# Kernel optimization log

Hardware: AMD Instinct MI355X
Metric: run time of the kernel (lower is better)

## Reference

```python
import math
import jax
import jax.numpy as jnp
from jax import lax

D_MODEL = 1024
BATCH = 2
SEQ = 8192
DEPTH = 4

GRID_W = 64
CTX_LEN = 256
HEAD_DIM = 64
A_HEADS = 4
B_HEADS = 8
B_KV = 2
C_HEADS = 8
C_KV = 2
WINDOW = 128
QBLK = 128
D_FF = 4 * D_MODEL
ROPE_THETA = 10000.0
EPS = 1e-6
SUBLN_EPS = 1e-5

A_W = A_HEADS * 2 * HEAD_DIM
B_W = B_HEADS * HEAD_DIM
C_W = C_HEADS * HEAD_DIM
MIX_W = A_W + B_W + C_W
B_KW = B_KV * HEAD_DIM
C_KW = C_KV * HEAD_DIM
IN_SIZES = (A_W, A_W, A_W, B_W, B_KW, B_KW, C_W, C_KW, C_KW, 3 * D_MODEL)
IN_SPLITS = tuple(sum(IN_SIZES[:i + 1]) for i in range(len(IN_SIZES) - 1))
IN_W = sum(IN_SIZES)


def rms_norm(x, gain, eps=EPS):
    x32 = x.astype(jnp.float32)
    y = x32 * lax.rsqrt(jnp.mean(jnp.square(x32), axis=-1, keepdims=True) + eps)
    return (y * gain.astype(jnp.float32)).astype(x.dtype)


def modulate(x, gain, shift, scale):
    return rms_norm(x, gain) * (1 + scale) + shift


def axial_tables(rows):
    row = jnp.repeat(jnp.arange(rows, dtype=jnp.int32), GRID_W).astype(jnp.float32)
    col = jnp.tile(jnp.arange(GRID_W, dtype=jnp.int32), rows).astype(jnp.float32)
    half = HEAD_DIM // 2
    inv_freq = jnp.power(ROPE_THETA, -jnp.arange(0, half, 2, dtype=jnp.float32) / half)
    ang_r = row[:, None] * inv_freq[None, :]
    ang_c = col[:, None] * inv_freq[None, :]
    return (jnp.cos(ang_r)[None, :, None, :], jnp.sin(ang_r)[None, :, None, :],
            jnp.cos(ang_c)[None, :, None, :], jnp.sin(ang_c)[None, :, None, :])


def _rot(x, cos, sin):
    x1, x2 = jnp.split(x, 2, axis=-1)
    return jnp.concatenate([x1 * cos - x2 * sin, x2 * cos + x1 * sin], axis=-1)


def rope_2d(x, tabs):
    cos_r, sin_r, cos_c, sin_c = tabs
    xr, xc = jnp.split(x.astype(jnp.float32), 2, axis=-1)
    return jnp.concatenate([_rot(xr, cos_r, sin_r), _rot(xc, cos_c, sin_c)], axis=-1).astype(x.dtype)


def rope_pairs(x, tabs):
    b, n, h, m, d = x.shape
    return rope_2d(x.reshape(b, n, h * m, d), tabs).reshape(b, n, h, m, d)


def split_proj(p):
    b, n, _ = p.shape
    qa, ka, va, qb, kb, vb, qc, kc, vc, gt = jnp.split(p, IN_SPLITS, axis=-1)
    return (qa.reshape(b, n, A_HEADS, 2, HEAD_DIM), ka.reshape(b, n, A_HEADS, 2, HEAD_DIM),
            va.reshape(b, n, A_HEADS, 2 * HEAD_DIM),
            qb.reshape(b, n, B_HEADS, HEAD_DIM), kb.reshape(b, n, B_KV, HEAD_DIM), vb.reshape(b, n, B_KV, HEAD_DIM),
            qc.reshape(b, n, C_HEADS, HEAD_DIM), kc.reshape(b, n, C_KV, HEAD_DIM), vc.reshape(b, n, C_KV, HEAD_DIM),
            gt)


def gqa_attend(q, k, v, sink=None):
    b, sq, h, d = q.shape
    kvh = k.shape[2]
    g = h // kvh
    nblk = sq // QBLK
    scale = d ** -0.5
    qb = q.reshape(b, nblk, QBLK, kvh, g, d).transpose(1, 0, 2, 3, 4, 5)

    def block(qi):
        s = jnp.einsum('bqngd,bknd->bngqk', qi, k, preferred_element_type=jnp.float32) * scale
        if sink is None:
            p = jax.nn.softmax(s, axis=-1)
        else:
            sk = sink.astype(jnp.float32).reshape(1, kvh, g, 1, 1)
            m = jnp.maximum(jnp.max(s, axis=-1, keepdims=True), sk)
            e = jnp.exp(s - m)
            p = e / (jnp.sum(e, axis=-1, keepdims=True) + jnp.exp(sk - m))
        return jnp.einsum('bngqk,bkne->bqnge', p.astype(v.dtype), v)

    o = lax.map(block, qb)
    return o.transpose(1, 0, 2, 3, 4, 5).reshape(b, sq, h, v.shape[-1])


def diff_attend(q, k, v, lam):
    b, sq, h, _, d = q.shape
    nblk = sq // QBLK
    scale = d ** -0.5
    qb = q.reshape(b, nblk, QBLK, h, 2, d).transpose(1, 0, 2, 3, 4, 5)

    def block(qi):
        s = jnp.einsum('bqhmd,bkhmd->bhmqk', qi, k, preferred_element_type=jnp.float32) * scale
        p = jax.nn.softmax(s, axis=-1)
        pd = p[:, :, 0] - lam * p[:, :, 1]
        return jnp.einsum('bhqk,bkhe->bqhe', pd.astype(v.dtype), v)

    o = lax.map(block, qb)
    return o.transpose(1, 0, 2, 3, 4).reshape(b, sq, h, v.shape[-1])


def window_attend(q, k, v, kc, vc, sink):
    b, s, h, d = q.shape
    kvh = k.shape[2]
    g = h // kvh
    nblk = s // QBLK
    scale = d ** -0.5

    def band(t):
        tp = jnp.pad(t, ((0, 0), (QBLK, QBLK), (0, 0), (0, 0))).reshape(b, nblk + 2, QBLK, kvh, t.shape[-1])
        return jnp.concatenate([tp[:, :-2], tp[:, 1:-1], tp[:, 2:]], axis=2)

    kband, vband = band(k), band(v)
    qb = q.reshape(b, nblk, QBLK, kvh, g, d)
    s_loc = jnp.einsum('bjqngd,bjknd->bjngqk', qb, kband, preferred_element_type=jnp.float32) * scale
    s_ctx = jnp.einsum('bjqngd,bknd->bjngqk', qb, kc, preferred_element_type=jnp.float32) * scale
    blk = jnp.arange(nblk, dtype=jnp.int32)[:, None, None]
    qpos = blk * QBLK + jnp.arange(QBLK, dtype=jnp.int32)[None, :, None]
    kpos = (blk - 1) * QBLK + jnp.arange(3 * QBLK, dtype=jnp.int32)[None, None, :]
    valid = (jnp.abs(kpos - qpos) <= WINDOW) & (kpos >= 0) & (kpos < s)
    s_loc = jnp.where(valid[None, :, None, None], s_loc, -jnp.inf)
    sk = sink.astype(jnp.float32).reshape(1, 1, kvh, g, 1, 1)
    m = jnp.maximum(jnp.maximum(jnp.max(s_loc, axis=-1, keepdims=True), jnp.max(s_ctx, axis=-1, keepdims=True)), sk)
    e_loc = jnp.exp(s_loc - m)
    e_ctx = jnp.exp(s_ctx - m)
    denom = jnp.sum(e_loc, axis=-1, keepdims=True) + jnp.sum(e_ctx, axis=-1, keepdims=True) + jnp.exp(sk - m)
    o = (jnp.einsum('bjngqk,bjkne->bjqnge', (e_loc / denom).astype(v.dtype), vband)
         + jnp.einsum('bjngqk,bkne->bjqnge', (e_ctx / denom).astype(v.dtype), vc))
    return o.reshape(b, s, h, v.shape[-1])


def diff_post(o, g_subln, lam_init):
    b, n = o.shape[:2]
    return (rms_norm(o, g_subln, SUBLN_EPS) * (1.0 - lam_init)).reshape(b, n, A_W)


def flat_heads(o):
    b, n = o.shape[:2]
    return o.reshape(b, n, -1)


def merge_branches(oa, ob, oc, gt, w_branch, w_out):
    ga, gb, gc = jnp.split(jax.nn.sigmoid(gt), 3, axis=-1)
    z = (ga * (oa @ w_branch[:A_W]) + gb * (ob @ w_branch[A_W:A_W + B_W])
         + gc * (oc @ w_branch[A_W + B_W:]))
    return z @ w_out


def sq_relu_mlp(h, w1, w2):
    return jnp.square(jax.nn.relu(h @ w1)) @ w2


def setup_inputs(seed: int = 0) -> dict:
    key = jax.random.key(seed)
    ks = jax.random.split(key, 24)
    f32 = jnp.float32
    L = DEPTH

    def nrm(k, shape, scale):
        return jax.random.normal(k, shape, f32) * scale

    return {
        'x': nrm(ks[0], (BATCH, SEQ, D_MODEL), 1.0),
        'c': nrm(ks[1], (BATCH, D_MODEL), 1.0),
        'ctx': nrm(ks[2], (BATCH, CTX_LEN, D_MODEL), 1.0),
        'c_ctx': nrm(ks[3], (D_MODEL,), 1.0),
        'w_ada': nrm(ks[4], (L, D_MODEL, 6 * D_MODEL), 0.5 * D_MODEL ** -0.5),
        'b_ada': nrm(ks[5], (L, 6 * D_MODEL), 0.01),
        'g_pre_mix': 1.0 + nrm(ks[6], (L, D_MODEL), 0.02),
        'g_post_mix': 1.0 + nrm(ks[7], (L, D_MODEL), 0.02),
        'g_pre_ff': 1.0 + nrm(ks[8], (L, D_MODEL), 0.02),
        'g_post_ff': 1.0 + nrm(ks[9], (L, D_MODEL), 0.02),
        'w_in': nrm(ks[10], (L, D_MODEL, IN_W), D_MODEL ** -0.5),
        'g_qnorm': 1.0 + nrm(ks[11], (L, HEAD_DIM), 0.02),
        'g_knorm': 1.0 + nrm(ks[12], (L, HEAD_DIM), 0.02),
        'lam_q1': nrm(ks[13], (L, HEAD_DIM), 0.1),
        'lam_k1': nrm(ks[14], (L, HEAD_DIM), 0.1),
        'lam_q2': nrm(ks[15], (L, HEAD_DIM), 0.1),
        'lam_k2': nrm(ks[16], (L, HEAD_DIM), 0.1),
        'g_subln': 1.0 + nrm(ks[17], (L, 2 * HEAD_DIM), 0.02),
        'sink': nrm(ks[18], (L, C_HEADS), 0.5),
        'w_branch': nrm(ks[19], (L, MIX_W, D_MODEL), A_W ** -0.5),
        'w_out': nrm(ks[20], (L, D_MODEL, D_MODEL), D_MODEL ** -0.5),
        'w_ff1': nrm(ks[21], (L, D_MODEL, D_FF), D_MODEL ** -0.5),
        'w_ff2': nrm(ks[22], (L, D_FF, D_MODEL), D_FF ** -0.5),
    }


def reference(x, c, ctx, c_ctx, w_ada, b_ada, g_pre_mix, g_post_mix, g_pre_ff, g_post_ff, w_in, g_qnorm, g_knorm,
              lam_q1, lam_k1, lam_q2, lam_k2, g_subln, sink, w_branch, w_out, w_ff1, w_ff2):
    n_tok = x.shape[1]
    rows = n_tok // GRID_W
    tabs = axial_tables(rows)
    y = ctx
    silu_c = jax.nn.silu(c)
    silu_cc = jax.nn.silu(c_ctx)
    for l in range(DEPTH):
        lam_init = 0.8 - 0.6 * math.exp(-0.3 * l)
        lam = (jnp.exp(jnp.sum(lam_q1[l].astype(jnp.float32) * lam_k1[l].astype(jnp.float32)))
               - jnp.exp(jnp.sum(lam_q2[l].astype(jnp.float32) * lam_k2[l].astype(jnp.float32))) + lam_init)
        sh1, sc1, gm1, sh2, sc2, gm2 = jnp.split((silu_c @ w_ada[l] + b_ada[l])[:, None, :], 6, axis=-1)
        csh1, csc1, cgm1, csh2, csc2, cgm2 = jnp.split((silu_cc @ w_ada[l] + b_ada[l])[None, None, :], 6, axis=-1)

        qa_x, ka_x, va_x, qb_x, kb_x, vb_x, qc_x, kc_x, vc_x, gt_x = split_proj(
            modulate(x, g_pre_mix[l], sh1, sc1) @ w_in[l])
        qa_y, ka_y, va_y, qb_y, kb_y, vb_y, qc_y, kc_y, vc_y, gt_y = split_proj(
            modulate(y, g_pre_mix[l], csh1, csc1) @ w_in[l])
        qa_x = rope_pairs(qa_x, tabs)
        ka_x = rope_pairs(ka_x, tabs)
        qb_x = rope_2d(rms_norm(qb_x, g_qnorm[l]), tabs)
        kb_x = rope_2d(rms_norm(kb_x, g_knorm[l]), tabs)
        kb_y = rms_norm(kb_y, g_knorm[l])
        qc_x = rope_2d(qc_x, tabs)
        kc_x = rope_2d(kc_x, tabs)

        oa_x = diff_attend(qa_x, jnp.concatenate([ka_x, ka_y], axis=1), jnp.concatenate([va_x, va_y], axis=1), lam)
        ob_x = gqa_attend(qb_x, jnp.concatenate([kb_x, kb_y], axis=1), jnp.concatenate([vb_x, vb_y], axis=1))
        oc_x = window_attend(qc_x, kc_x, vc_x, kc_y, vc_y, sink[l])
        mix_x = merge_branches(diff_post(oa_x, g_subln[l], lam_init), flat_heads(ob_x), flat_heads(oc_x),
                               gt_x, w_branch[l], w_out[l])
        x = x + gm1 * rms_norm(mix_x, g_post_mix[l])
        x = x + gm2 * rms_norm(sq_relu_mlp(modulate(x, g_pre_ff[l], sh2, sc2), w_ff1[l], w_ff2[l]), g_post_ff[l])

        if l < DEPTH - 1:
            qb_y = rms_norm(qb_y, g_qnorm[l])
            oa_y = diff_attend(qa_y, ka_y, va_y, lam)
            ob_y = gqa_attend(qb_y, kb_y, vb_y)
            oc_y = gqa_attend(qc_y, kc_y, vc_y, sink[l])
            mix_y = merge_branches(diff_post(oa_y, g_subln[l], lam_init), flat_heads(ob_y), flat_heads(oc_y),
                                   gt_y, w_branch[l], w_out[l])
            y = y + cgm1 * rms_norm(mix_y, g_post_mix[l])
            y = y + cgm2 * rms_norm(sq_relu_mlp(modulate(y, g_pre_ff[l], csh2, csc2), w_ff1[l], w_ff2[l]),
                                    g_post_ff[l])
    return x
```

## Files before the change

### kernel.hip

```cpp
#include <hip/hip_runtime.h>
#include <hip/hip_cooperative_groups.h>
#include <cstdio>
#include <cstdint>
namespace cg = cooperative_groups;
namespace pg8 {
#define PG8_LAS __attribute__((address_space(3)))
typedef unsigned short bf16_t;
typedef short bf16x8 __attribute__((ext_vector_type(8)));
typedef float f32x4 __attribute__((ext_vector_type(4)));
typedef unsigned u32x4 __attribute__((ext_vector_type(4)));
constexpr int BM = 256, BK = 64, HALF = 128, HTB = HALF * BK * 2  , STAGE_BYTES = 8 * HTB, NXCD = 8, WGM = 8;

__host__ __device__ __forceinline__ int lds_byte(int r, int c) { const int st = (r >> 4) * 2 + (c >> 5), rr = r & 15, cc = c & 31, ob = rr * 64 + cc * 2; return st * 1024 + (ob ^ (((ob >> 9) & 1) << 5)); }
__host__ __device__ __forceinline__ void stage_rc(int b, int& R, int& C) { const int st = b / 1024, sb = b % 1024, swz = sb ^ (((sb >> 9) & 1) << 5); R = (st >> 1) * 16 + swz / 64; C = (st & 1) * 32 + (swz % 64) / 2; }
__host__ __device__ __forceinline__ int perm32(int rho) { const int n = rho >> 4, i = rho & 15; return 8 * (i >> 2) + 4 * n + (i & 3); }

struct Unit { int pm, pn, koff, nt; };
struct Gemm { const bf16_t* A; const bf16_t* Bt; int M, N, K; };

struct StaticOrder {
    int nM, nN, nwg, G, c;
    __host__ __device__ void init(int M, int N, int G_, int c_) { nM = M / BM; nN = N / BM; nwg = nM * nN; G = G_; c = c_; }
    __host__ __device__ bool next(int i, Unit& u) const {
        const long L = (long)i * G + c; if (L >= nwg) return false;
// ... 328 lines not shown
#pragma unroll
                for (int bj = 0; bj < 2; ++bj)
#pragma unroll
                    for (int n = 0; n < 2; ++n) *(f32x4*)(rowp + 128 * bj + 16 * n) = acc[ai][bj][m][n];
            }
    }
};
struct CtxSplitOrder {
    pg8::StaticOrder S; int G, c, nl, ksplit, klen, npieces;
    __device__ void init(int N, int K, int G_, int c_, bool with_ctx) { S.init(ML, N, G_, c_); G = G_; c = c_; const int nwg = (ML / 256) * (N / 256); nl = c < nwg ? (nwg - c + G - 1) / G : 0;
        ksplit = 8; klen = K / 8; npieces = with_ctx ? (MC / 256) * (N / 256) * ksplit : 0; }
    __device__ bool next(int i, pg8::Unit& u) const {
        if (i < nl) return S.next(i, u);
        const int q = (i - nl) * G + c; if (q >= npieces) return false;
        const int tile = q / ksplit, kc = q % ksplit; u.pm = ML / 256 + (tile >> 2); u.pn = tile & 3; u.koff = kc * klen; u.nt = klen / 64; return true;
    }
    __device__ __forceinline__ void a_ready(const pg8::Unit&) const {}
    __device__ __forceinline__ void done(const pg8::Unit&) const {}
};
struct EpiF32Split {
    static constexpr bool PERM = false, AFTER_DRAIN = false;
    float* T; float* TC; int klen;
    __device__ __forceinline__ void operator()(const f32x4 (&acc)[2][2][4][2], const pg8::Unit& u, int wr, int wc, int fr, int fq) const {
        const int col0 = u.pn * 256 + wc * 32 + 4 * fq;
        if (u.pm < ML / 256) {
            const int row0 = u.pm * 256 + wr * 64 + fr;
#pragma unroll
            for (int ai = 0; ai < 2; ++ai)
#pragma unroll
                for (int m = 0; m < 4; ++m) {
                    float* rowp = T + (size_t)(row0 + ai * 128 + m * 16) * DM + col0;
#pragma unroll
                    for (int bj = 0; bj < 2; ++bj)
#pragma unroll
                        for (int n = 0; n < 2; ++n) *(f32x4*)(rowp + 128 * bj + 16 * n) = acc[ai][bj][m][n];
                }
        } else {
            const int row0 = (u.pm - ML / 256) * 256 + wr * 64 + fr;
#pragma unroll
            for (int ai = 0; ai < 2; ++ai)
#pragma unroll
                for (int m = 0; m < 4; ++m) {
                    float* rowp = TC + ((size_t)(u.koff / klen) * MC + row0 + ai * 128 + m * 16) * DM + col0;
#pragma unroll
                    for (int bj = 0; bj < 2; ++bj)
#pragma unroll
                        for (int n = 0; n < 2; ++n) *(f32x4*)(rowp + 128 * bj + 16 * n) = acc[ai][bj][m][n];
                }
        }
    }
};
struct EpiSqRelu {
    static constexpr bool PERM = true, AFTER_DRAIN = false;
    bf16_t* U; int ldc;
    __device__ __forceinline__ void operator()(const f32x4 (&acc)[2][2][4][2], const pg8::Unit& u, int wr, int wc, int fr, int fq) const {
        const int row0 = u.pm * 256 + wr * 64 + fr, col0 = u.pn * 256 + wc * 32 + 8 * fq;
#pragma unroll
        for (int ai = 0; ai < 2; ++ai)
#pragma unroll
            for (int m = 0; m < 4; ++m) {
                bf16_t* rowp = U + (size_t)(row0 + ai * 128 + m * 16) * ldc + col0;
#pragma unroll
                for (int bj = 0; bj < 2; ++bj) {
                    f32x4 v0 = acc[ai][bj][m][0], v1 = acc[ai][bj][m][1];
#pragma unroll
                    for (int j = 0; j < 4; ++j) { const float a = fmaxf(v0[j], 0.f), c = fmaxf(v1[j], 0.f); v0[j] = a * a; v1[j] = c * c; }
                    u32x4 w; w.x = cvtpk(v0[0], v0[1]); w.y = cvtpk(v0[2], v0[3]); w.z = cvtpk(v1[0], v1[1]); w.w = cvtpk(v1[2], v1[3]);
                    *(u32x4*)(rowp + 128 * bj) = w;
                }
            }
    }
};

constexpr int KP = 72, VP = 72;
constexpr int KBUFB = 64 * KP * 2, VBUFB = 128 * VP * 2, ABUFB = KBUFB + VBUFB;

template <int DV>
__device__ __forceinline__ void attn_pass(f32x16 (&o)[DV / 32], const bf16_t* qrow, const bf16_t* Kb, int kpitch, const bf16_t* Vtb,
                                          int s0a, int s0b, int s1a, int s1b, bool has_sink, float m_init, float l_init, bool win, int qpos, int qw0, LAS unsigned char* lds) {
    const int tid = otid(), lane = tid & 63, r32 = lane & 31, hi = lane >> 5;
    bf16x8 qf[4];
#pragma unroll
    for (int d0 = 0; d0 < 4; ++d0) qf[d0] = *(const bf16x8*)(qrow + 16 * d0 + 8 * hi);
#pragma unroll
    for (int i = 0; i < DV / 32; ++i)
#pragma unroll
        for (int r = 0; r < 16; ++r) o[i][r] = 0.f;
    float mref = has_sink ? m_init : 0.f, lrun = l_init;
    bool first = !has_sink;
    f32x16 negm;
#pragma unroll
    for (int r = 0; r < 16; ++r) negm[r] = -mref;
    const int n0 = (s0b - s0a) >> 6, nt = n0 + ((s1b - s1a) >> 6);
    const int lrow = tid >> 3, lch = tid & 7;
    const bf16_t* kg = Kb + (size_t)lrow * kpitch + lch * 8;
    const bf16_t* vg = Vtb + (size_t)lrow * NKV + lch * 8;
    const int prow = (lrow & ~12) | ((lrow & 4) << 1) | ((lrow & 8) >> 1);
    const unsigned kst = (unsigned)((prow * KP + lch * 8) * 2), vst = (unsigned)(KBUFB + (lrow * VP + lch * 8) * 2);
    u32x4 kr, vr0, vr1;
    {
        const int k0 = (0 < n0) ? s0a : s1a;
        kr = *(const u32x4*)(kg + (size_t)k0 * kpitch); vr0 = *(const u32x4*)(vg + k0);
        if (DV == 128) vr1 = *(const u32x4*)(vg + (size_t)64 * NKV + k0);
        *(LAS u32x4*)(lds + kst) = kr;
        *(LAS u32x4*)(lds + vst) = vr0;
        if (DV == 128) *(LAS u32x4*)(lds + vst + 64 * VP * 2) = vr1;
    }
    asm volatile("" : "+v"(qf[0]), "+v"(qf[1]), "+v"(qf[2]), "+v"(qf[3]));
    __syncthreads();
    for (int t = 0; t < nt; ++t) {
        const int k0 = (t < n0) ? (s0a + (t << 6)) : (s1a + ((t - n0) << 6));
        const bool more = (t + 1 < nt);
        if (more) {
            const int k1 = (t + 1 < n0) ? (s0a + ((t + 1) << 6)) : (s1a + ((t + 1 - n0) << 6));
            kr = *(const u32x4*)(kg + (size_t)k1 * kpitch); vr0 = *(const u32x4*)(vg + k1);
            if (DV == 128) vr1 = *(const u32x4*)(vg + (size_t)64 * NKV + k1);
        }
        const LAS unsigned char* Kl = lds + (t & 1) * ABUFB;
        const LAS unsigned char* Vl = Kl + KBUFB;
        const bool masked = win && (t < n0);
        const bool skip = masked && ((k0 + 63 < qw0 - 128) || (k0 > qw0 + 31 + 128));
        if (!skip) {
            f32x16 p0, p1;
            {
                bf16x8 kf[8];
#pragma unroll
                for (int d0 = 0; d0 < 4; ++d0) {
                    kf[2 * d0] = *(const LAS bf16x8*)(Kl + (r32 * KP + 16 * d0 + 8 * hi) * 2);
                    kf[2 * d0 + 1] = *(const LAS bf16x8*)(Kl + ((32 + r32) * KP + 16 * d0 + 8 * hi) * 2);
                }
                __builtin_amdgcn_sched_barrier(0);
                p0 = __builtin_amdgcn_mfma_f32_32x32x16_bf16(kf[0], qf[0], negm, 0, 0, 0); p1 = __builtin_amdgcn_mfma_f32_32x32x16_bf16(kf[1], qf[0], negm, 0, 0, 0);
#pragma unroll
                for (int d0 = 1; d0 < 4; ++d0) { p0 = __builtin_amdgcn_mfma_f32_32x32x16_bf16(kf[2 * d0], qf[d0], p0, 0, 0, 0); p1 = __builtin_amdgcn_mfma_f32_32x32x16_bf16(kf[2 * d0 + 1], qf[d0], p1, 0, 0, 0); }
                __builtin_amdgcn_sched_barrier(0);
            }
            bf16x8 vfa[8];
#pragma unroll
            for (int db = 0; db < 2; ++db)
#pragma unroll
                for (int c = 0; c < 4; ++c) vfa[db * 4 + c] = *(const LAS bf16x8*)(Vl + ((32 * db + r32) * VP + 16 * c + 8 * hi) * 2);
            if (masked) {
#pragma unroll
                for (int r = 0; r < 16; ++r) {
                    const int kv = k0 + 16 * (r >> 3) + 8 * hi + 4 * ((r >> 2) & 1) + (r & 3);
                    int d0 = kv - qpos; d0 = d0 < 0 ? -d0 : d0; int d1 = kv + 32 - qpos; d1 = d1 < 0 ? -d1 : d1;
                    if (d0 > 128) p0[r] = -1e30f;
                    if (d1 > 128) p1[r] = -1e30f;
                }
            }
#define MX3(a, b, c) __builtin_fmaxf(__builtin_fmaxf((a), (b)), (c))
            float ma = MX3(p0[0], p0[1], p1[0]), mb = MX3(p0[2], p0[3], p1[1]); ma = MX3(ma, p1[2], p1[3]);
#pragma unroll
            for (int r = 4; r < 16; r += 4) { ma = MX3(ma, p0[r], p0[r + 1]); mb = MX3(mb, p0[r + 2], p0[r + 3]); ma = MX3(ma, p1[r], p1[r + 1]); mb = MX3(mb, p1[r + 2], p1[r + 3]); }
#undef MX3
            float mx = fmaxf(ma, mb);
            mx = fmaxf(mx, __shfl_xor(mx, 32));
            if (first || __any(mx > 8.f)) {
                const float dl = first ? mx : fmaxf(mx, 0.f);
                const float alpha = first ? 1.f : __builtin_amdgcn_exp2f(-dl);
                mref += dl; lrun *= alpha;
#pragma unroll
                for (int r = 0; r < 16; ++r) { p0[r] -= dl; p1[r] -= dl; negm[r] = -mref; }
#pragma unroll
                for (int i = 0; i < DV / 32; ++i)
#pragma unroll
                    for (int r = 0; r < 16; ++r) o[i][r] *= alpha;
                first = false;
            }
            float rs0 = 0.f, rs1 = 0.f;
#pragma unroll
            for (int r = 0; r < 16; ++r) { p0[r] = __builtin_amdgcn_exp2f(p0[r]); p1[r] = __builtin_amdgcn_exp2f(p1[r]); rs0 += p0[r]; rs1 += p1[r]; }
            lrun += rs0 + rs1;
            bf16x8 pk[4];
            { u32x4 w;
              w.x = cvtpk(p0[0], p0[1]); w.y = cvtpk(p0[2], p0[3]); w.z = cvtpk(p0[4], p0[5]); w.w = cvtpk(p0[6], p0[7]); pk[0] = __builtin_bit_cast(bf16x8, w);
              w.x = cvtpk(p0[8], p0[9]); w.y = cvtpk(p0[10], p0[11]); w.z = cvtpk(p0[12], p0[13]); w.w = cvtpk(p0[14], p0[15]); pk[1] = __builtin_bit_cast(bf16x8, w);
              w.x = cvtpk(p1[0], p1[1]); w.y = cvtpk(p1[2], p1[3]); w.z = cvtpk(p1[4], p1[5]); w.w = cvtpk(p1[6], p1[7]); pk[2] = __builtin_bit_cast(bf16x8, w);
              w.x = cvtpk(p1[8], p1[9]); w.y = cvtpk(p1[10], p1[11]); w.z = cvtpk(p1[12], p1[13]); w.w = cvtpk(p1[14], p1[15]); pk[3] = __builtin_bit_cast(bf16x8, w); }
            __builtin_amdgcn_sched_barrier(0);
            if (DV == 128) {
                bf16x8 vfb[8];
#pragma unroll
                for (int db = 2; db < 4; ++db)
#pragma unroll
                    for (int c = 0; c < 4; ++c) vfb[(db - 2) * 4 + c] = *(const LAS bf16x8*)(Vl + ((32 * db + r32) * VP + 16 * c + 8 * hi) * 2);
#pragma unroll
                for (int db = 0; db < 2; ++db)
#pragma unroll
                    for (int c = 0; c < 4; ++c) {
                        o[db] = __builtin_amdgcn_mfma_f32_32x32x16_bf16(vfa[db * 4 + c], pk[c], o[db], 0, 0, 0);
                    }
                __builtin_amdgcn_sched_barrier(0);
#pragma unroll
                for (int db = 2; db < DV / 32; ++db)
#pragma unroll
                    for (int c = 0; c < 4; ++c) {
                        o[db] = __builtin_amdgcn_mfma_f32_32x32x16_bf16(vfb[(db - 2) * 4 + c], pk[c], o[db], 0, 0, 0);
                    }
            } else {
#pragma unroll
                for (int db = 0; db < 2; ++db)
#pragma unroll
                    for (int c = 0; c < 4; ++c) {
                        o[db] = __builtin_amdgcn_mfma_f32_32x32x16_bf16(vfa[db * 4 + c], pk[c], o[db], 0, 0, 0);
                    }
            }
            __builtin_amdgcn_sched_barrier(0);
        }
        if (more) {
            const unsigned bo = ((t + 1) & 1) * ABUFB;
            *(LAS u32x4*)(lds + bo + kst) = kr;
            *(LAS u32x4*)(lds + bo + vst) = vr0;
            if (DV == 128) *(LAS u32x4*)(lds + bo + vst + 64 * VP * 2) = vr1;
        }
        __syncthreads();
    }
    const float lt = lrun + __shfl_xor(lrun, 32);
    const float inv = 1.f / lt;
#pragma unroll
    for (int i = 0; i < DV / 32; ++i)
#pragma unroll
        for (int r = 0; r < 16; ++r) o[i][r] *= inv;
}

__device__ __forceinline__ void attn_pass2(f32x16 (&o)[2][2], const bf16_t* qrow0  , const bf16_t* Kb, const bf16_t* Vtb,
                                           int s0a, int s0b, int s1a, int s1b, bool has_sink, float m_init0, float m_init1, float l_init, bool win, int qpos, int qw0, LAS unsigned char* lds) {
    const int tid = otid(), lane = tid & 63, r32 = lane & 31, hi = lane >> 5;
    constexpr int kpitch = 128;
    bf16x8 qf[2][4];
#pragma unroll
    for (int rb = 0; rb < 2; ++rb)
#pragma unroll
        for (int d0 = 0; d0 < 4; ++d0) qf[rb][d0] = *(const bf16x8*)(qrow0 + 64 * rb + 16 * d0 + 8 * hi);
#pragma unroll
    for (int rb = 0; rb < 2; ++rb)
#pragma unroll
        for (int i = 0; i < 2; ++i)
#pragma unroll
            for (int r = 0; r < 16; ++r) o[rb][i][r] = 0.f;
    float mref[2] = {has_sink ? m_init0 : 0.f, has_sink ? m_init1 : 0.f}, lrun[2] = {l_init, l_init};
    bool first = !has_sink;
    const int n0 = (s0b - s0a) >> 6, nt = n0 + ((s1b - s1a) >> 6);
#define LANE_ADDR() const int tl_ = otid(); const int lrow = tl_ >> 3, lch = tl_ & 7; const bf16_t* kg = Kb + (size_t)lrow * kpitch + lch * 8; const bf16_t* vg = Vtb + (size_t)lrow * NKV + lch * 8; \
        const int prow_ = (lrow & ~12) | ((lrow & 4) << 1) | ((lrow & 8) >> 1); \
        const unsigned kst = (unsigned)((prow_ * KP + lch * 8) * 2), vst = (unsigned)(KBUFB + (lrow * VP + lch * 8) * 2)
#define TILE_K0(t) (((t) < n0) ? (s0a + ((t) << 6)) : (s1a + (((t) - n0) << 6)))
    u32x4 kr, vr0;
    { LANE_ADDR(); const int k0 = TILE_K0(0); kr = *(const u32x4*)(kg + (size_t)k0 * kpitch); vr0 = *(const u32x4*)(vg + k0);
      *(LAS u32x4*)(lds + kst) = kr; *(LAS u32x4*)(lds + vst) = vr0; }
    asm volatile("" : "+v"(qf[0][0]), "+v"(qf[0][1]), "+v"(qf[0][2]), "+v"(qf[0][3]), "+v"(qf[1][0]), "+v"(qf[1][1]), "+v"(qf[1][2]), "+v"(qf[1][3]));
    __syncthreads();
    for (int t = 0; t < nt; ++t) {
        const int k0 = TILE_K0(t);
        const bool more = (t + 1 < nt);
        if (more) { LANE_ADDR(); const int k1 = TILE_K0(t + 1); kr = *(const u32x4*)(kg + (size_t)k1 * kpitch); vr0 = *(const u32x4*)(vg + k1); }
        const LAS unsigned char* Kl = lds + (t & 1) * ABUFB;
        const LAS unsigned char* Vl = Kl + KBUFB;
        const bool masked = win && (t < n0);
        const bool skip = masked && ((k0 + 63 < qw0 - 128) || (k0 > qw0 + 31 + 128));
        if (!skip) {
            f32x16 p[2][2];
            {
                const f32x16 z = {0.f, 0.f, 0.f, 0.f, 0.f, 0.f, 0.f, 0.f, 0.f, 0.f, 0.f, 0.f, 0.f, 0.f, 0.f, 0.f};
#pragma unroll
                for (int g = 0; g < 2; ++g) {
                    bf16x8 kf[4];
#pragma unroll
                    for (int d = 0; d < 2; ++d) {
                        kf[2 * d] = *(const LAS bf16x8*)(Kl + (r32 * KP + 16 * (2 * g + d) + 8 * hi) * 2);
                        kf[2 * d + 1] = *(const LAS bf16x8*)(Kl + ((32 + r32) * KP + 16 * (2 * g + d) + 8 * hi) * 2);
                    }
                    __builtin_amdgcn_sched_barrier(0);
#pragma unroll
                    for (int rb = 0; rb < 2; ++rb)
#pragma unroll
                        for (int d = 0; d < 2; ++d) {
                            if (g == 0 && d == 0) { p[rb][0] = __builtin_amdgcn_mfma_f32_32x32x16_bf16(kf[0], qf[rb][0], z, 0, 0, 0); p[rb][1] = __builtin_amdgcn_mfma_f32_32x32x16_bf16(kf[1], qf[rb][0], z, 0, 0, 0); }
                            else { p[rb][0] = __builtin_amdgcn_mfma_f32_32x32x16_bf16(kf[2 * d], qf[rb][2 * g + d], p[rb][0], 0, 0, 0); p[rb][1] = __builtin_amdgcn_mfma_f32_32x32x16_bf16(kf[2 * d + 1], qf[rb][2 * g + d], p[rb][1], 0, 0, 0); }
                        }
                    __builtin_amdgcn_sched_barrier(0);
                }
            }
            bf16x8 pk[2][4];
            const bool domask = masked && !((k0 >= qw0 + 31 - 128) && (k0 + 63 <= qw0 + 128));
            const int ub = k0 - qpos + 128 + 8 * hi;
#define MX3(a, b, c) __builtin_fmaxf(__builtin_fmaxf((a), (b)), (c))
#pragma unroll
            for (int rb = 0; rb < 2; ++rb) {
                f32x16& p0 = p[rb][0]; f32x16& p1 = p[rb][1];
                if (domask) {
#pragma unroll
                    for (int r = 0; r < 16; ++r) { const unsigned u0 = (unsigned)(ub + 16 * (r >> 3) + 4 * ((r >> 2) & 1) + (r & 3)); if (u0 > 256u) p0[r] = -1e30f; if (u0 + 32u > 256u) p1[r] = -1e30f; }
                }
                float ma = MX3(p0[0], p0[1], p1[0]), mb = MX3(p0[2], p0[3], p1[1]); ma = MX3(ma, p1[2], p1[3]);
#pragma unroll
                for (int r = 4; r < 16; r += 4) { ma = MX3(ma, p0[r], p0[r + 1]); mb = MX3(mb, p0[r + 2], p0[r + 3]); ma = MX3(ma, p1[r], p1[r + 1]); mb = MX3(mb, p1[r + 2], p1[r + 3]); }
                float mx = fmaxf(ma, mb);
                mx = fmaxf(mx, __shfl_xor(mx, 32)) - mref[rb];
                if (first || __any(mx > 8.f)) {
                    const float dl = first ? mx : fmaxf(mx, 0.f);
                    const float alpha = first ? 1.f : __builtin_amdgcn_exp2f(-dl);
                    mref[rb] += dl; lrun[rb] *= alpha;
#pragma unroll
                    for (int i = 0; i < 2; ++i)
#pragma unroll
                        for (int r = 0; r < 16; ++r) o[rb][i][r] *= alpha;
                }
                const float mr = mref[rb];
                float rs0 = 0.f, rs1 = 0.f;
#pragma unroll
                for (int r = 0; r < 16; ++r) { p0[r] = __builtin_amdgcn_exp2f(p0[r] - mr); p1[r] = __builtin_amdgcn_exp2f(p1[r] - mr); rs0 += p0[r]; rs1 += p1[r]; }
                lrun[rb] += rs0 + rs1;
                u32x4 w;
                w.x = cvtpk(p0[0], p0[1]); w.y = cvtpk(p0[2], p0[3]); w.z = cvtpk(p0[4], p0[5]); w.w = cvtpk(p0[6], p0[7]); pk[rb][0] = __builtin_bit_cast(bf16x8, w);
                w.x = cvtpk(p0[8], p0[9]); w.y = cvtpk(p0[10], p0[11]); w.z = cvtpk(p0[12], p0[13]); w.w = cvtpk(p0[14], p0[15]); pk[rb][1] = __builtin_bit_cast(bf16x8, w);
                w.x = cvtpk(p1[0], p1[1]); w.y = cvtpk(p1[2], p1[3]); w.z = cvtpk(p1[4], p1[5]); w.w = cvtpk(p1[6], p1[7]); pk[rb][2] = __builtin_bit_cast(bf16x8, w);
                w.x = cvtpk(p1[8], p1[9]); w.y = cvtpk(p1[10], p1[11]); w.z = cvtpk(p1[12], p1[13]); w.w = cvtpk(p1[14], p1[15]); pk[rb][3] = __builtin_bit_cast(bf16x8, w);
            }
#undef MX3
            first = false;
#pragma unroll
            for (int db = 0; db < 2; ++db) {
                bf16x8 vfr[4];
#pragma unroll
                for (int c = 0; c < 4; ++c) vfr[c] = *(const LAS bf16x8*)(Vl + ((32 * db + r32) * VP + 16 * c + 8 * hi) * 2);
#pragma unroll
                for (int c = 0; c < 4; ++c) {
                    const bf16x8 vf = vfr[c];
                    o[0][db] = __builtin_amdgcn_mfma_f32_32x32x16_bf16(vf, pk[0][c], o[0][db], 0, 0, 0);
                    o[1][db] = __builtin_amdgcn_mfma_f32_32x32x16_bf16(vf, pk[1][c], o[1][db], 0, 0, 0);
                }
            }
        }
        if (more) { LANE_ADDR(); const unsigned bo = ((t + 1) & 1) * ABUFB; *(LAS u32x4*)(lds + bo + kst) = kr; *(LAS u32x4*)(lds + bo + vst) = vr0; }
        __syncthreads();
    }
#undef TILE_K0
#undef LANE_ADDR
#pragma unroll
    for (int rb = 0; rb < 2; ++rb) {
        const float lt = lrun[rb] + __shfl_xor(lrun[rb], 32);
        const float inv = 1.f / lt;
#pragma unroll
        for (int i = 0; i < 2; ++i)
#pragma unroll
            for (int r = 0; r < 16; ++r) o[rb][i][r] *= inv;
    }
}

struct AttnPtrs { unsigned char* R; bf16_t* OA; float* scr; const float *gsub, *sink; const float* lamp; int layer; };

__device__ __forceinline__ void attn_phase(const AttnPtrs& P, bool do_ctx, LAS unsigned char* lds) {
    const int NU = 1024 + (do_ctx ? 32 : 0);
    for (int u = obx(); u < NU; u += gridDim.x) {
        const int tid = otid(), lane = tid & 63, r32 = lane & 31, hi = lane >> 5;
        const int wid = __builtin_amdgcn_readfirstlane(tid >> 6);
        int kind, b, h, row0, qp0, s0a, s0b, s1a = SEQ, s1b = SEQ; bool win = false, sinkon = false;
        if (u < 256) { kind = 0; const int bh = u & 7, qb = u >> 3; b = bh >> 2; h = bh & 3; qp0 = qb * 256; row0 = b * SEQ + qp0; s0a = 0; s0b = NKV; }
        else if (u < 1024) {
            kind = (u < 768) ? 1 : 2; int qb;
            if (kind == 1) { const int v = u - 256; const int bh = ((v & 7) << 1) | ((v >> 3) & 1); qb = v >> 4; b = bh >> 3; h = bh & 7; }
            else { const int v = u - 768; const int x = v & 7; qb = v >> 3; b = x >> 2; h = 2 * (x & 3); }
            qp0 = qb * 256; row0 = b * SEQ + qp0;
            if (kind == 1) { s0a = 0; s0b = NKV; }
            else { s0a = qp0 - 128 < 0 ? 0 : qp0 - 128; s0b = qp0 + 384 > SEQ ? SEQ : qp0 + 384; s1a = SEQ; s1b = NKV; win = true; sinkon = true; }
        } else {
            const int w = u - 1024;
            if (w < 8) { kind = 0; b = w >> 2; h = w & 3; }
            else if (w < 24) { kind = 1; b = (w - 8) >> 3; h = (w - 8) & 7; }
            else { kind = 2; b = (w - 24) >> 2; h = 2 * ((w - 24) & 3); sinkon = true; }
            qp0 = 0; row0 = ML + b * CTXL; s0a = SEQ; s0b = NKV;
        }
        const int myrow = row0 + wid * 32 + r32;
        const int qw0 = qp0 + wid * 32, qpos = qw0 + r32;
        if (kind == 0) {
            unsigned o1p[4][8];
#pragma unroll 1
            for (int mp = 0; mp < 2; ++mp) {
                f32x16 o[4];
                attn_pass<128>(o, (const bf16_t*)(P.R + R_QA) + (size_t)myrow * 512 + h * 128 + mp * 64, (const bf16_t*)(P.R + R_KA) + (size_t)b * NKV * 512 + h * 128 + mp * 64, 512,
                               (const bf16_t*)(P.R + R_VTA) + ((size_t)b * 512 + h * 128) * NKV, s0a, s0b, s1a, s1b, false, 0.f, 0.f, false, qpos, qw0, lds);
                if (mp == 0) {
#pragma unroll
                    for (int i = 0; i < 4; ++i)
#pragma unroll
                        for (int k = 0; k < 8; ++k) o1p[i][k] = cvtpk(o[i][2 * k], o[i][2 * k + 1]);
                } else {
                    float ss = 0.f;
                    int ly_ = P.layer; asm volatile("" : "+s"(ly_));
                    const float lam_ = P.lamp[ly_];
#pragma unroll
                    for (int i = 0; i < 4; ++i)
#pragma unroll
                        for (int k = 0; k < 8; ++k) {
                            const float d0 = bf_lo(o1p[i][k]) - lam_ * o[i][2 * k], d1 = bf_hi(o1p[i][k]) - lam_ * o[i][2 * k + 1];
                            o[i][2 * k] = d0; o[i][2 * k + 1] = d1; ss += d0 * d0 + d1 * d1;
                        }
                    ss += __shfl_xor(ss, 32);
                    const float sc = rsqrtf(ss * (1.f / 128.f) + 1e-5f) * (1.f - lam_init_of(ly_));
                    bf16_t* op = P.OA + (size_t)myrow * 512 + h * 128 + 4 * hi;
#pragma unroll
                    for (int i = 0; i < 4; ++i)
#pragma unroll
                        for (int g = 0; g < 4; ++g) {
                            const f32x4 gs = *(const f32x4*)(P.gsub + 32 * i + 8 * g + 4 * hi);
                            u32x2 w; w.x = cvtpk(o[i][4 * g] * sc * gs[0], o[i][4 * g + 1] * sc * gs[1]); w.y = cvtpk(o[i][4 * g + 2] * sc * gs[2], o[i][4 * g + 3] * sc * gs[3]);
                            *(u32x2*)(op + 32 * i + 8 * g) = w;
                        }
                }
            }
        } else {
            const bf16_t* Q = (const bf16_t*)(P.R + (kind == 1 ? R_QB : R_QC)); const bf16_t* K = (const bf16_t*)(P.R + (kind == 1 ? R_KB : R_KC)); const bf16_t* VT = (const bf16_t*)(P.R + (kind == 1 ? R_VTB : R_VTC)); bf16_t* O = P.OA + (size_t)MT * 512 * kind;
            const int kvh = h >> 2;
            if (kind == 1) {
                f32x16 o[2];
                attn_pass<64>(o, Q + (size_t)myrow * 512 + h * 64, K + (size_t)b * NKV * 128 + kvh * 64, 128, VT + ((size_t)b * 128 + kvh * 64) * NKV,
                              s0a, s0b, s1a, s1b, false, 0.f, 0.f, false, qpos, qw0, lds);
                bf16_t* op = O + (size_t)myrow * 512 + h * 64 + 4 * hi;
#pragma unroll
                for (int i = 0; i < 2; ++i)
#pragma unroll
                    for (int g = 0; g < 4; ++g) { u32x2 w; w.x = cvtpk(o[i][4 * g], o[i][4 * g + 1]); w.y = cvtpk(o[i][4 * g + 2], o[i][4 * g + 3]); *(u32x2*)(op + 32 * i + 8 * g) = w; }
            } else {
                const float m0 = P.sink[h] * LOG2E, m1 = P.sink[h + 1] * LOG2E, l0 = hi == 0 ? 1.f : 0.f;
                f32x16 o[2][2];
                attn_pass2(o, Q + (size_t)myrow * 512 + h * 64, K + (size_t)b * NKV * 128 + kvh * 64, VT + ((size_t)b * 128 + kvh * 64) * NKV,
                           s0a, s0b, s1a, s1b, true, m0, m1, l0, win, qpos, qw0, lds);
                const int tid2 = otid();
                bf16_t* op = O + (size_t)(row0 + (tid2 >> 6) * 32 + (tid2 & 31)) * 512 + h * 64 + 4 * ((tid2 & 63) >> 5);
#pragma unroll
                for (int rb = 0; rb < 2; ++rb)
#pragma unroll
                    for (int i = 0; i < 2; ++i)
#pragma unroll
                        for (int g = 0; g < 4; ++g) { u32x2 w; w.x = cvtpk(o[rb][i][4 * g], o[rb][i][4 * g + 1]); w.y = cvtpk(o[rb][i][4 * g + 2], o[rb][i][4 * g + 3]); *(u32x2*)(op + 64 * rb + 32 * i + 8 * g) = w; }
            }
        }
    }
}

__device__ __forceinline__ int nat_col_of(int n) {
    if (n < 2304) {
        const int s = 4 * (n >> 8) + ((n & 127) >> 5), d = 32 * ((n & 255) >> 7) + (n & 31);
        int base;
        if (s < 8) base = 64 * s; else if (s < 16) base = 512 + 64 * (s - 8); else if (s < 24) base = 1536 + 64 * (s - 16);
        else if (s < 32) base = 2304 + 64 * (s - 24); else if (s < 34) base = 2048 + 64 * (s - 32); else base = 2816 + 64 * (s - 34);
        return base + d;
    }
    if (n < 2816) return 1024 + (n - 2304);
    if (n < 2944) return 2176 + (n - 2816);
    return n;
}
__device__ __forceinline__ void transpose_item(const float* W, int K, int N, bf16_t* WT, int nat0, int out0, int k0, LAS float* scr, int lane) {
#pragma unroll 8
    for (int i = 0; i < 32; ++i) { const int kk = 2 * i + (lane >> 5); scr[kk * 33 + (lane & 31)] = W[(size_t)(k0 + kk) * N + nat0 + (lane & 31)]; }
    asm volatile("s_waitcnt lgkmcnt(0)" ::: "memory");
    const int c = lane & 7;
#pragma unroll
    for (int j = 0; j < 4; ++j) { const int n = (lane >> 3) + 8 * j; const LAS float* s = scr + (8 * c) * 33 + n;
        u32x4 o; o.x = cvtpk(s[0 * 33], s[1 * 33]); o.y = cvtpk(s[2 * 33], s[3 * 33]); o.z = cvtpk(s[4 * 33], s[5 * 33]); o.w = cvtpk(s[6 * 33], s[7 * 33]);
        *(u32x4*)(WT + (size_t)(out0 + n) * K + k0 + 8 * c) = o; }
    asm volatile("s_waitcnt lgkmcnt(0)" ::: "memory");
}
__device__ __forceinline__ void convert_weights(const Args& a, int l, LAS unsigned char* lds) {
    const int tid = otid(), lane = tid & 63, wave = tid >> 6;
    LAS float* scr = (LAS float*)(lds + wave * 16384);
    const int gw = obx() * NWAVES + wave, NGW = gridDim.x * NWAVES;
    constexpr int I_IN = 16 * 192, I_BR = 8 * 32, I_OUT = 16 * 32, I_F1 = 16 * 128, I_F2 = 64 * 32;
    constexpr int NIT = I_IN + 3 * I_BR + I_OUT + I_F1 + I_F2;
    bf16_t* w_in_t = (bf16_t*)(wsp() + WS_WIN); bf16_t* w_br_t = (bf16_t*)(wsp() + WS_WBR); bf16_t* w_out_t = (bf16_t*)(wsp() + WS_WOUT);
    bf16_t* w_f1_t = (bf16_t*)(wsp() + WS_WF1); bf16_t* w_f2_t = (bf16_t*)(wsp() + WS_WF2);
    for (int it = gw; it < NIT; it += NGW) {
        int r = it;
        if (r < I_IN) { const int kb = r / 192, nb = r % 192; transpose_item(inp(I_WIN) + (size_t)l * DM * INW, DM, INW, w_in_t, nat_col_of(32 * nb), 32 * nb, 64 * kb, scr, lane); continue; } r -= I_IN;
        if (r < 3 * I_BR) { const int i = r / I_BR, q = r % I_BR, kb = q / 32, nb = q % 32;
            transpose_item(inp(I_WBR) + ((size_t)l * 1536 + i * 512) * DM, 512, DM, w_br_t + (size_t)i * DM * 512, 32 * nb, 32 * nb, 64 * kb, scr, lane); continue; } r -= 3 * I_BR;
        if (r < I_OUT) { const int kb = r / 32, nb = r % 32; transpose_item(inp(I_WOUT) + (size_t)l * DM * DM, DM, DM, w_out_t, 32 * nb, 32 * nb, 64 * kb, scr, lane); continue; } r -= I_OUT;
        if (r < I_F1) { const int kb = r / 128, nb = r % 128; transpose_item(inp(I_WF1) + (size_t)l * DM * DFF, DM, DFF, w_f1_t, 32 * nb, 32 * nb, 64 * kb, scr, lane); continue; } r -= I_F1;
        { const int kb = r / 32, nb = r % 32; transpose_item(inp(I_WF2) + (size_t)l * DFF * DM, DFF, DM, w_f2_t, 32 * nb, 32 * nb, 64 * kb, scr, lane); }
    }
}
__device__ __forceinline__ float silu_f(float x) { return x / (1.f + __expf(-x)); }

__device__ __forceinline__ void prologue_small(const Args& a, LAS unsigned char* lds) {
    const int tid = otid();
    if (obx() == 0) {
        float* rope = (float*)(wsp() + WS_ROPE);
        for (int e = tid; e < 128 * 16; e += NTHREADS) {
            const int pos = e >> 4, i = e & 15;
            const float invf = exp2f(-(float)i * (13.287712379549449f / 16.f));
            const float ang = (float)pos * invf;
            const float k = rintf(ang * 0.15915494309189535f);
            float r = fmaf(-k, 6.2831854820251465f, ang); r = fmaf(-k, -1.7484555e-7f, r);
            rope[pos * 32 + i] = __cosf(r); rope[pos * 32 + 16 + i] = __sinf(r);
        }
        if (tid < 256) {
            const int l = tid >> 6, i = tid & 63;
            const float s1 = wave_sum(inp(I_LQ1)[l * 64 + i] * inp(I_LK1)[l * 64 + i]);
            const float s2 = wave_sum(inp(I_LQ2)[l * 64 + i] * inp(I_LK2)[l * 64 + i]);
            if (i == 0) ((float*)(wsp() + WS_LAM))[l] = expf(s1) - expf(s2) + lam_init_of(l);
        }
    }
    LAS float* sv = (LAS float*)lds;
    LAS float* red = (LAS float*)(lds + 12288);
    for (int e = tid; e < 3 * 1024; e += NTHREADS) { const int v = e >> 10, k = e & 1023; sv[e] = silu_f(v < 2 ? inp(I_C)[v * 1024 + k] : inp(I_CCTX)[k]); }
// ... 223 lines not shown
```

Baseline: 6.940 ms.

## Process two GQA heads per work unit in mixer B attention to share K/V loads

Adds attn_pass2b, which computes two query heads that share one KV head per work unit. Each K/V tile is loaded once and feeds both heads, and the Q fragments are staged in LDS to keep register pressure down. Mixer B's work units are halved to match, so each unit does twice the work and there are fewer, heavier units. The asm register barriers on the Q fragments in the existing attention passes are also moved to sit right after the Q loads, which changes instruction scheduling. The risk is lower parallelism, extra LDS use, and a shared softmax reference between the two heads.

```diff
diff --git a/kernel.hip b/kernel.hip
--- a/kernel.hip
+++ b/kernel.hip
@@ -434,6 +434,7 @@
     bf16x8 qf[4];
 #pragma unroll
     for (int d0 = 0; d0 < 4; ++d0) qf[d0] = *(const bf16x8*)(qrow + 16 * d0 + 8 * hi);
+    asm volatile("" : "+v"(qf[0]), "+v"(qf[1]), "+v"(qf[2]), "+v"(qf[3]));
 #pragma unroll
     for (int i = 0; i < DV / 32; ++i)
 #pragma unroll
@@ -458,7 +459,6 @@
         *(LAS u32x4*)(lds + vst) = vr0;
         if (DV == 128) *(LAS u32x4*)(lds + vst + 64 * VP * 2) = vr1;
     }
-    asm volatile("" : "+v"(qf[0]), "+v"(qf[1]), "+v"(qf[2]), "+v"(qf[3]));
     __syncthreads();
     for (int t = 0; t < nt; ++t) {
         const int k0 = (t < n0) ? (s0a + (t << 6)) : (s1a + ((t - n0) << 6));
@@ -585,6 +585,7 @@
     for (int rb = 0; rb < 2; ++rb)
 #pragma unroll
         for (int d0 = 0; d0 < 4; ++d0) qf[rb][d0] = *(const bf16x8*)(qrow0 + 64 * rb + 16 * d0 + 8 * hi);
+    asm volatile("" : "+v"(qf[0][0]), "+v"(qf[0][1]), "+v"(qf[0][2]), "+v"(qf[0][3]), "+v"(qf[1][0]), "+v"(qf[1][1]), "+v"(qf[1][2]), "+v"(qf[1][3]));
 #pragma unroll
     for (int rb = 0; rb < 2; ++rb)
 #pragma unroll
@@ -601,7 +602,6 @@
     u32x4 kr, vr0;
     { LANE_ADDR(); const int k0 = TILE_K0(0); kr = *(const u32x4*)(kg + (size_t)k0 * kpitch); vr0 = *(const u32x4*)(vg + k0);
       *(LAS u32x4*)(lds + kst) = kr; *(LAS u32x4*)(lds + vst) = vr0; }
-    asm volatile("" : "+v"(qf[0][0]), "+v"(qf[0][1]), "+v"(qf[0][2]), "+v"(qf[0][3]), "+v"(qf[1][0]), "+v"(qf[1][1]), "+v"(qf[1][2]), "+v"(qf[1][3]));
     __syncthreads();
     for (int t = 0; t < nt; ++t) {
         const int k0 = TILE_K0(t);
@@ -701,27 +701,152 @@
     }
 }
 
+__device__ __forceinline__ void attn_pass2b(f32x16 (&o)[2][2], const bf16_t* qrow0, const bf16_t* Kb, const bf16_t* Vtb, int ka, int kb, LAS unsigned char* lds) {
+    const int tid = otid(), lane = tid & 63, r32 = lane & 31, hi = lane >> 5;
+    constexpr int kpitch = 128;
+    LAS bf16x8* ql = (LAS bf16x8*)(lds + 2 * ABUFB) + tid;
+    {
+        bf16x8 qf[8];
+#pragma unroll
+        for (int i = 0; i < 8; ++i) qf[i] = *(const bf16x8*)(qrow0 + 64 * (i >> 2) + 16 * (i & 3) + 8 * hi);
+#pragma unroll
+        for (int i = 0; i < 8; ++i) ql[i * 512] = qf[i];
+    }
+#pragma unroll
+    for (int rb = 0; rb < 2; ++rb)
+#pragma unroll
+        for (int i = 0; i < 2; ++i)
+#pragma unroll
+            for (int r = 0; r < 16; ++r) o[rb][i][r] = 0.f;
+    float mref = 0.f, lrun[2] = {0.f, 0.f};
+    f32x16 negm;
+#pragma unroll
+    for (int r = 0; r < 16; ++r) negm[r] = 0.f;
+    bool first = true;
+    const int nt = (kb - ka) >> 6;
+#define LANE_ADDR() const int tl_ = otid(); const int lrow = tl_ >> 3, lch = tl_ & 7; const bf16_t* kg = Kb + (size_t)(ka + lrow) * kpitch + lch * 8; const bf16_t* vg = Vtb + (size_t)lrow * NKV + ka + lch * 8; \
+        const int prow_ = (lrow & ~12) | ((lrow & 4) << 1) | ((lrow & 8) >> 1); \
+        const unsigned kst = (unsigned)((prow_ * KP + lch * 8) * 2), vst = (unsigned)(KBUFB + (lrow * VP + lch * 8) * 2)
+    u32x4 kr, vr0;
+    { LANE_ADDR(); kr = *(const u32x4*)kg; vr0 = *(const u32x4*)vg; *(LAS u32x4*)(lds + kst) = kr; *(LAS u32x4*)(lds + vst) = vr0; }
+    __syncthreads();
+    for (int t = 0; t < nt; ++t) {
+        const bool more = (t + 1 < nt);
+        if (more) { LANE_ADDR(); kr = *(const u32x4*)(kg + (size_t)((t + 1) << 6) * kpitch); vr0 = *(const u32x4*)(vg + ((t + 1) << 6)); }
+        const LAS unsigned char* Kl = lds + (t & 1) * ABUFB;
+        const LAS unsigned char* Vl = Kl + KBUFB;
+        f32x16 p[2][2];
+#pragma unroll
+        for (int g = 0; g < 2; ++g) {
+            bf16x8 kf[4], qq[2][2];
+#pragma unroll
+            for (int d = 0; d < 2; ++d) {
+                kf[2 * d] = *(const LAS bf16x8*)(Kl + (r32 * KP + 16 * (2 * g + d) + 8 * hi) * 2);
+                kf[2 * d + 1] = *(const LAS bf16x8*)(Kl + ((32 + r32) * KP + 16 * (2 * g + d) + 8 * hi) * 2);
+                qq[0][d] = ql[(2 * g + d) * 512]; qq[1][d] = ql[(4 + 2 * g + d) * 512];
+            }
+            __builtin_amdgcn_sched_barrier(0);
+#pragma unroll
+            for (int rb = 0; rb < 2; ++rb)
+#pragma unroll
+                for (int d = 0; d < 2; ++d) {
+                    if (g == 0 && d == 0) { p[rb][0] = __builtin_amdgcn_mfma_f32_32x32x16_bf16(kf[0], qq[rb][0], negm, 0, 0, 0); p[rb][1] = __builtin_amdgcn_mfma_f32_32x32x16_bf16(kf[1], qq[rb][0], negm, 0, 0, 0); }
+                    else { p[rb][0] = __builtin_amdgcn_mfma_f32_32x32x16_bf16(kf[2 * d], qq[rb][d], p[rb][0], 0, 0, 0); p[rb][1] = __builtin_amdgcn_mfma_f32_32x32x16_bf16(kf[2 * d + 1], qq[rb][d], p[rb][1], 0, 0, 0); }
+                }
+            __builtin_amdgcn_sched_barrier(0);
+        }
+#define MX3(a, b, c) __builtin_fmaxf(__builtin_fmaxf((a), (b)), (c))
+        float mx;
+        {
+            float ma = MX3(p[0][0][0], p[0][0][1], p[0][1][0]), mb = MX3(p[1][0][0], p[1][0][1], p[1][1][0]);
+#pragma unroll
+            for (int rb = 0; rb < 2; ++rb) {
+                const f32x16& p0 = p[rb][0]; const f32x16& p1 = p[rb][1];
+                ma = MX3(ma, p0[2], p0[3]); mb = MX3(mb, p1[1], p1[2]); ma = MX3(ma, p1[3], p0[4]);
+#pragma unroll
+                for (int r = 5; r < 16; r += 2) { ma = MX3(ma, p0[r], p0[r + (r < 15 ? 1 : 0)]); mb = MX3(mb, p1[r - 1], p1[r]); }
+            }
+            mx = fmaxf(ma, mb);
+            mx = fmaxf(mx, __shfl_xor(mx, 32));
+        }
+#undef MX3
+        if (first || __any(mx > 8.f)) {
+            const float dl = first ? mx : fmaxf(mx, 0.f);
+            const float alpha = first ? 1.f : __builtin_amdgcn_exp2f(-dl);
+            mref += dl; lrun[0] *= alpha; lrun[1] *= alpha;
+#pragma unroll
+            for (int r = 0; r < 16; ++r) negm[r] = -mref;
+#pragma unroll
+            for (int rb = 0; rb < 2; ++rb) {
+#pragma unroll
+                for (int r = 0; r < 16; ++r) { p[rb][0][r] -= dl; p[rb][1][r] -= dl; }
+#pragma unroll
+                for (int i = 0; i < 2; ++i)
+#pragma unroll
+                    for (int r = 0; r < 16; ++r) o[rb][i][r] *= alpha;
+            }
+            first = false;
+        }
+        bf16x8 pk[2][4];
+#pragma unroll
+        for (int rb = 0; rb < 2; ++rb) {
+            f32x16& p0 = p[rb][0]; f32x16& p1 = p[rb][1];
+            float rs0 = 0.f, rs1 = 0.f;
+#pragma unroll
+            for (int r = 0; r < 16; ++r) { p0[r] = __builtin_amdgcn_exp2f(p0[r]); p1[r] = __builtin_amdgcn_exp2f(p1[r]); rs0 += p0[r]; rs1 += p1[r]; }
+            lrun[rb] += rs0 + rs1;
+            u32x4 w;
+            w.x = cvtpk(p0[0], p0[1]); w.y = cvtpk(p0[2], p0[3]); w.z = cvtpk(p0[4], p0[5]); w.w = cvtpk(p0[6], p0[7]); pk[rb][0] = __builtin_bit_cast(bf16x8, w);
+            w.x = cvtpk(p0[8], p0[9]); w.y = cvtpk(p0[10], p0[11]); w.z = cvtpk(p0[12], p0[13]); w.w = cvtpk(p0[14], p0[15]); pk[rb][1] = __builtin_bit_cast(bf16x8, w);
+            w.x = cvtpk(p1[0], p1[1]); w.y = cvtpk(p1[2], p1[3]); w.z = cvtpk(p1[4], p1[5]); w.w = cvtpk(p1[6], p1[7]); pk[rb][2] = __builtin_bit_cast(bf16x8, w);
+            w.x = cvtpk(p1[8], p1[9]); w.y = cvtpk(p1[10], p1[11]); w.z = cvtpk(p1[12], p1[13]); w.w = cvtpk(p1[14], p1[15]); pk[rb][3] = __builtin_bit_cast(bf16x8, w);
+        }
+#pragma unroll
+        for (int db = 0; db < 2; ++db) {
+            bf16x8 vfr[4];
+#pragma unroll
+            for (int c = 0; c < 4; ++c) vfr[c] = *(const LAS bf16x8*)(Vl + ((32 * db + r32) * VP + 16 * c + 8 * hi) * 2);
+#pragma unroll
+            for (int c = 0; c < 4; ++c) {
+                o[0][db] = __builtin_amdgcn_mfma_f32_32x32x16_bf16(vfr[c], pk[0][c], o[0][db], 0, 0, 0);
+                o[1][db] = __builtin_amdgcn_mfma_f32_32x32x16_bf16(vfr[c], pk[1][c], o[1][db], 0, 0, 0);
+            }
+        }
+        if (more) { LANE_ADDR(); const unsigned bo = ((t + 1) & 1) * ABUFB; *(LAS u32x4*)(lds + bo + kst) = kr; *(LAS u32x4*)(lds + bo + vst) = vr0; }
+        __syncthreads();
+    }
+#undef LANE_ADDR
+#pragma unroll
+    for (int rb = 0; rb < 2; ++rb) {
+        const float lt = lrun[rb] + __shfl_xor(lrun[rb], 32);
+        const float inv = 1.f / lt;
+#pragma unroll
+        for (int i = 0; i < 2; ++i)
+#pragma unroll
+            for (int r = 0; r < 16; ++r) o[rb][i][r] *= inv;
+    }
+}
+
 struct AttnPtrs { unsigned char* R; bf16_t* OA; float* scr; const float *gsub, *sink; const float* lamp; int layer; };
 
 __device__ __forceinline__ void attn_phase(const AttnPtrs& P, bool do_ctx, LAS unsigned char* lds) {
-    const int NU = 1024 + (do_ctx ? 32 : 0);
+    const int NU = 768 + (do_ctx ? 24 : 0);
     for (int u = obx(); u < NU; u += gridDim.x) {
         const int tid = otid(), lane = tid & 63, r32 = lane & 31, hi = lane >> 5;
         const int wid = __builtin_amdgcn_readfirstlane(tid >> 6);
         int kind, b, h, row0, qp0, s0a, s0b, s1a = SEQ, s1b = SEQ; bool win = false, sinkon = false;
         if (u < 256) { kind = 0; const int bh = u & 7, qb = u >> 3; b = bh >> 2; h = bh & 3; qp0 = qb * 256; row0 = b * SEQ + qp0; s0a = 0; s0b = NKV; }
-        else if (u < 1024) {
-            kind = (u < 768) ? 1 : 2; int qb;
-            if (kind == 1) { const int v = u - 256; const int bh = ((v & 7) << 1) | ((v >> 3) & 1); qb = v >> 4; b = bh >> 3; h = bh & 7; }
-            else { const int v = u - 768; const int x = v & 7; qb = v >> 3; b = x >> 2; h = 2 * (x & 3); }
+        else if (u < 768) {
+            kind = (u < 512) ? 1 : 2; int qb;
+            { const int v = (u - 256) & 255; const int x = v & 7; qb = v >> 3; b = x >> 2; h = 2 * (x & 3); }
             qp0 = qb * 256; row0 = b * SEQ + qp0;
             if (kind == 1) { s0a = 0; s0b = NKV; }
             else { s0a = qp0 - 128 < 0 ? 0 : qp0 - 128; s0b = qp0 + 384 > SEQ ? SEQ : qp0 + 384; s1a = SEQ; s1b = NKV; win = true; sinkon = true; }
         } else {
-            const int w = u - 1024;
+            const int w = u - 768;
             if (w < 8) { kind = 0; b = w >> 2; h = w & 3; }
-            else if (w < 24) { kind = 1; b = (w - 8) >> 3; h = (w - 8) & 7; }
-            else { kind = 2; b = (w - 24) >> 2; h = 2 * ((w - 24) & 3); sinkon = true; }
+            else if (w < 16) { kind = 1; b = (w - 8) >> 2; h = 2 * ((w - 8) & 3); }
+            else { kind = 2; b = (w - 16) >> 2; h = 2 * ((w - 16) & 3); sinkon = true; }
             qp0 = 0; row0 = ML + b * CTXL; s0a = SEQ; s0b = NKV;
         }
         const int myrow = row0 + wid * 32 + r32;
@@ -766,14 +891,16 @@
             const bf16_t* Q = (const bf16_t*)(P.R + (kind == 1 ? R_QB : R_QC)); const bf16_t* K = (const bf16_t*)(P.R + (kind == 1 ? R_KB : R_KC)); const bf16_t* VT = (const bf16_t*)(P.R + (kind == 1 ? R_VTB : R_VTC)); bf16_t* O = P.OA + (size_t)MT * 512 * kind;
             const int kvh = h >> 2;
             if (kind == 1) {
-                f32x16 o[2];
-                attn_pass<64>(o, Q + (size_t)myrow * 512 + h * 64, K + (size_t)b * NKV * 128 + kvh * 64, 128, VT + ((size_t)b * 128 + kvh * 64) * NKV,
-                              s0a, s0b, s1a, s1b, false, 0.f, 0.f, false, qpos, qw0, lds);
-                bf16_t* op = O + (size_t)myrow * 512 + h * 64 + 4 * hi;
-#pragma unroll
-                for (int i = 0; i < 2; ++i)
-#pragma unroll
-                    for (int g = 0; g < 4; ++g) { u32x2 w; w.x = cvtpk(o[i][4 * g], o[i][4 * g + 1]); w.y = cvtpk(o[i][4 * g + 2], o[i][4 * g + 3]); *(u32x2*)(op + 32 * i + 8 * g) = w; }
+                f32x16 o[2][2];
+                attn_pass2b(o, Q + (size_t)myrow * 512 + h * 64, K + (size_t)b * NKV * 128 + kvh * 64, VT + ((size_t)b * 128 + kvh * 64) * NKV, s0a, s0b, lds);
+                const int tid2 = otid();
+                bf16_t* op = O + (size_t)(row0 + (tid2 >> 6) * 32 + (tid2 & 31)) * 512 + h * 64 + 4 * ((tid2 & 63) >> 5);
+#pragma unroll
+                for (int rb = 0; rb < 2; ++rb)
+#pragma unroll
+                    for (int i = 0; i < 2; ++i)
+#pragma unroll
+                        for (int g = 0; g < 4; ++g) { u32x2 w; w.x = cvtpk(o[rb][i][4 * g], o[rb][i][4 * g + 1]); w.y = cvtpk(o[rb][i][4 * g + 2], o[rb][i][4 * g + 3]); *(u32x2*)(op + 64 * rb + 32 * i + 8 * g) = w; }
             } else {
                 const float m0 = P.sink[h] * LOG2E, m1 = P.sink[h + 1] * LOG2E, l0 = hi == 0 ? 1.f : 0.f;
                 f32x16 o[2][2];
```

Result: faster. 6.780 ms (-2.3%).
